# Optimization experiments

Hardware: AMD Instinct MI355X
Metric: run time of the kernel (lower is better)

## Reference

```python
import jax, jax.numpy as jnp
from jax import lax

D_MODEL = 2048
BATCH = 2
SEQ = 16384
DEPTH = 4
DEC_BATCH = 32
DEC_SEQ = 16
PAST_LEN = 1024

CHUNK = 64
LEFT_CHUNKS = 8
BAND_PAST = LEFT_CHUNKS * CHUNK
BAND = BAND_PAST + CHUNK
REL_CLIP = 128
TOK_W = 1024
A_HEADS = 8
A_DIM = 128
B_HEADS = 4
B_DIM = 256
N_MEM_HEADS = 4
MEM_DIM = 128
MEM_W = N_MEM_HEADS * MEM_DIM
IN_W = 3 * TOK_W + MEM_W
N_MEM = 256
D_FF = 3072
SB_BLOCK = 128
N_A_LAYERS = (DEPTH + 1) // 2
N_B_LAYERS = DEPTH // 2
EPS = 1e-6
NEG_INF = -1e30
SB_NEG = -1e4


def _normalize(x):
    x32 = x.astype(jnp.float32)
    r = lax.rsqrt(jnp.mean(x32 * x32, axis=-1, keepdims=True) + EPS)
    return (x32 * r).astype(x.dtype)


def _rms(x, g):
    return (_normalize(x).astype(jnp.float32) * g.astype(jnp.float32)).astype(x.dtype)


def _ffn(x, g, w_in, w_out):
    n = _normalize(x)
    w = g[:, None] * w_in
    a = n @ w[:, :D_FF]
    b = n @ w[:, D_FF:]
    return (jax.nn.silu(a) * b) @ (0.5 * w_out)


def _project(x, g, w_in, heads, dim):
    B, T, _ = x.shape
    n = _normalize(x)
    w = g[:, None] * w_in
    q = (n @ w[:, :TOK_W]).reshape(B, T, heads, dim)
    k = (n @ w[:, TOK_W:2 * TOK_W]).reshape(B, T, heads, dim)
    v = (n @ w[:, 2 * TOK_W:3 * TOK_W]).reshape(B, T, heads, dim)
    qm = (n @ w[:, 3 * TOK_W:]).reshape(B, T, N_MEM_HEADS, MEM_DIM)
    return q, k, v, qm


def _merge(tok, mo, w_out):
    B, T = tok.shape[:2]
    return jnp.concatenate([tok.reshape(B, T, TOK_W), mo.reshape(B, T, MEM_W)], axis=-1) @ w_out


def _mem_kv(mem, g, w_kv, k_gain):
    B, M, _ = mem.shape
    kv = _normalize(mem) @ (g[:, None] * w_kv)
    mk = _rms(kv[..., :MEM_W].reshape(B, M, N_MEM_HEADS, MEM_DIM), k_gain)
    mv = kv[..., MEM_W:].reshape(B, M, N_MEM_HEADS, MEM_DIM)
    return mk, mv


def _mem_attn(qm, q_gain, mk, mv):
    q = _rms(qm, q_gain) * (MEM_DIM ** -0.5)
    s = jnp.einsum('bqhd,bmhd->bhqm', q, mk).astype(jnp.float32)
    p = jax.nn.softmax(s, axis=-1).astype(mv.dtype)
    return jnp.einsum('bhqm,bmhd->bqhd', p, mv)


def _band_bias(rel_bias, q_pos, k_pos):
    rel = jnp.clip(q_pos[:, None] - k_pos[None, :], -REL_CLIP, REL_CLIP) + REL_CLIP
    qc = q_pos // CHUNK
    kc = k_pos // CHUNK
    valid = (k_pos[None, :] >= 0) & (kc[None, :] <= qc[:, None]) & (kc[None, :] >= qc[:, None] - LEFT_CHUNKS)
    return jnp.where(valid[None], rel_bias[:, rel].astype(jnp.float32), NEG_INF)


def _band_core(q, k, v, bias):
    s = jnp.einsum('bqhd,bkhd->bhqk', q, k).astype(jnp.float32) + bias[None]
    p = jax.nn.softmax(s, axis=-1).astype(v.dtype)
    return jnp.einsum('bhqk,bkhd->bqhd', p, v)


def _band_prompt(q, k, v, rel_bias):
    B, T, H, Dh = q.shape
    pad = ((0, 0), (BAND_PAST, 0), (0, 0), (0, 0))
    k_pad = jnp.pad(k, pad)
    v_pad = jnp.pad(v, pad)
    bias0 = _band_bias(rel_bias, BAND_PAST + jnp.arange(CHUNK), jnp.arange(BAND))

    def one_chunk(c):
        start = c * CHUNK
        q_c = lax.dynamic_slice_in_dim(q, start, CHUNK, axis=1)
        k_c = lax.dynamic_slice_in_dim(k_pad, start, BAND, axis=1)
        v_c = lax.dynamic_slice_in_dim(v_pad, start, BAND, axis=1)
        k_pos = start - BAND_PAST + jnp.arange(BAND)
        bias = bias0 + jnp.where(k_pos >= 0, 0.0, NEG_INF)[None, None, :]
        return _band_core(q_c, k_c, v_c, bias)

    out = lax.map(one_chunk, jnp.arange(T // CHUNK))
    return jnp.moveaxis(out, 0, 1).reshape(B, T, H, Dh)


def _sb_attend(q, kp, vp, kd, vd, diag_mask):
    f32 = jnp.float32
    zd = jnp.where(diag_mask[None, None], jnp.einsum('bqhd,bkhd->bhqk', q, kd).astype(f32), SB_NEG)
    td = zd.shape[-1]
    u_d = (jnp.arange(td)[:, None] >= jnp.arange(td)[None, :]).astype(f32)
    loc_d = jnp.log1p(jnp.exp(zd)) @ u_d
    out = jnp.einsum('bhqk,bkhd->bqhd', jnp.exp(zd - loc_d).astype(vd.dtype), vd)
    n = kp.shape[1]
    if n:
        zo = jnp.einsum('bqhd,bnkhd->bhqnk', q, kp).astype(f32)
        u = (jnp.arange(SB_BLOCK)[:, None] >= jnp.arange(SB_BLOCK)[None, :]).astype(f32)
        loc_o = jnp.einsum('bhqnk,kj->bhqnj', jnp.log1p(jnp.exp(zo)), u)
        later = (jnp.arange(n)[:, None] > jnp.arange(n)[None, :]).astype(f32)
        aft = jnp.einsum('bhqm,mn->bhqn', loc_o[..., 0], later) + loc_d[..., 0:1]
        w = jnp.exp(zo - loc_o - aft[..., None]).astype(vp.dtype)
        out = out + jnp.einsum('bhqnk,bnkhd->bqhd', w, vp)
    return out


def _sb_prompt(q, k, v):
    B, T, H, Dh = q.shape
    mask = jnp.arange(SB_BLOCK)[None, :] < jnp.arange(SB_BLOCK)[:, None]
    outs = []
    for i in range(T // SB_BLOCK):
        lo, hi = i * SB_BLOCK, (i + 1) * SB_BLOCK
        kp = k[:, :lo].reshape(B, i, SB_BLOCK, H, Dh)
        vp = v[:, :lo].reshape(B, i, SB_BLOCK, H, Dh)
        outs.append(_sb_attend(q[:, lo:hi], kp, vp, k[:, lo:hi], v[:, lo:hi], mask))
    return jnp.concatenate(outs, axis=1)


def setup_inputs(seed: int = 0) -> dict:
    key = jax.random.key(seed)
    ks = jax.random.split(key, 32)
    f32 = jnp.float32
    a_cache = min(BAND_PAST, PAST_LEN)
    nrm = lambda k, shape, scale=1.0: jax.random.normal(k, shape, f32) * scale
    gain = lambda k, shape: 1.0 + 0.02 * jax.random.normal(k, shape, f32)
    return {
        'x_prompt': nrm(ks[0], (BATCH, SEQ, D_MODEL)),
        'x_sample': nrm(ks[1], (DEC_BATCH, DEC_SEQ, D_MODEL)),
        'mem_prompt': nrm(ks[2], (BATCH, N_MEM, D_MODEL)),
        'cache_a_k': nrm(ks[3], (N_A_LAYERS, DEC_BATCH, a_cache, A_HEADS, A_DIM)),
        'cache_a_v': nrm(ks[4], (N_A_LAYERS, DEC_BATCH, a_cache, A_HEADS, A_DIM)),
        'cache_b_k': nrm(ks[5], (N_B_LAYERS, DEC_BATCH, PAST_LEN, B_HEADS, B_DIM)),
        'cache_b_v': nrm(ks[6], (N_B_LAYERS, DEC_BATCH, PAST_LEN, B_HEADS, B_DIM)),
        'cache_mem_k': nrm(ks[7], (DEPTH, DEC_BATCH, N_MEM, N_MEM_HEADS, MEM_DIM)),
        'cache_mem_v': nrm(ks[8], (DEPTH, DEC_BATCH, N_MEM, N_MEM_HEADS, MEM_DIM)),
        'ffn1_norm': gain(ks[9], (DEPTH, D_MODEL)),
        'ffn1_w_in': nrm(ks[10], (DEPTH, D_MODEL, 2 * D_FF), D_MODEL ** -0.5),
        'ffn1_w_out': nrm(ks[11], (DEPTH, D_FF, D_MODEL), D_FF ** -0.5),
        'attn_norm': gain(ks[12], (DEPTH, D_MODEL)),
        'w_in': nrm(ks[13], (DEPTH, D_MODEL, IN_W), D_MODEL ** -0.5),
        'w_out': nrm(ks[14], (DEPTH, TOK_W + MEM_W, D_MODEL), (TOK_W + MEM_W) ** -0.5),
        'a_q_gain': gain(ks[15], (N_A_LAYERS, A_DIM)),
        'a_k_gain': gain(ks[16], (N_A_LAYERS, A_DIM)),
        'a_rel_bias': nrm(ks[17], (N_A_LAYERS, A_HEADS, 2 * REL_CLIP + 1), 0.1),
        'mem_norm': gain(ks[18], (DEPTH, D_MODEL)),
        'w_mem_kv': nrm(ks[19], (DEPTH, D_MODEL, 2 * MEM_W), D_MODEL ** -0.5),
        'mem_q_gain': gain(ks[20], (DEPTH, MEM_DIM)),
        'mem_k_gain': gain(ks[21], (DEPTH, MEM_DIM)),
        'ffn2_norm': gain(ks[22], (DEPTH, D_MODEL)),
        'ffn2_w_in': nrm(ks[23], (DEPTH, D_MODEL, 2 * D_FF), D_MODEL ** -0.5),
        'ffn2_w_out': nrm(ks[24], (DEPTH, D_FF, D_MODEL), D_FF ** -0.5),
    }


def reference(x_prompt, x_sample, mem_prompt, cache_a_k, cache_a_v, cache_b_k, cache_b_v,
              cache_mem_k, cache_mem_v, ffn1_norm, ffn1_w_in, ffn1_w_out, attn_norm, w_in, w_out,
              a_q_gain, a_k_gain, a_rel_bias, mem_norm, w_mem_kv, mem_q_gain, mem_k_gain,
              ffn2_norm, ffn2_w_in, ffn2_w_out):
    past = cache_b_k.shape[2]
    a_cache = cache_a_k.shape[2]
    n_dec, t_s = x_sample.shape[0], x_sample.shape[1]
    a_keep = min(BAND_PAST, x_prompt.shape[1])
    q_pos_s = past + jnp.arange(t_s)
    k_pos_a_s = jnp.concatenate([jnp.arange(past - a_cache, past), q_pos_s])
    sb_mask_s = jnp.arange(t_s)[None, :] < jnp.arange(t_s)[:, None]

    x_p, x_s = x_prompt, x_sample
    a_k_p, a_v_p, b_k_p, b_v_p, m_k_p, m_v_p = [], [], [], [], [], []
    a_k_s, a_v_s, b_k_s, b_v_s = [], [], [], []
    for l in range(DEPTH):
        j = l // 2
        x_p = x_p + _ffn(x_p, ffn1_norm[l], ffn1_w_in[l], ffn1_w_out[l])
        x_s = x_s + _ffn(x_s, ffn1_norm[l], ffn1_w_in[l], ffn1_w_out[l])
        if l % 2 == 0:
            qp, kp, vp, qmp = _project(x_p, attn_norm[l], w_in[l], A_HEADS, A_DIM)
            qs, ks_, vs, qms = _project(x_s, attn_norm[l], w_in[l], A_HEADS, A_DIM)
            qp, kp = _rms(qp, a_q_gain[j]) * (A_DIM ** -0.5), _rms(kp, a_k_gain[j])
            qs, ks_ = _rms(qs, a_q_gain[j]) * (A_DIM ** -0.5), _rms(ks_, a_k_gain[j])
            tok_p = _band_prompt(qp, kp, vp, a_rel_bias[j])
            k_all = jnp.concatenate([cache_a_k[j], ks_], axis=1)
            v_all = jnp.concatenate([cache_a_v[j], vs], axis=1)
            tok_s = _band_core(qs, k_all, v_all, _band_bias(a_rel_bias[j], q_pos_s, k_pos_a_s))
            a_k_p.append(kp[:, kp.shape[1] - a_keep:])
            a_v_p.append(vp[:, vp.shape[1] - a_keep:])
            a_k_s.append(ks_)
            a_v_s.append(vs)
        else:
            qp, kp, vp, qmp = _project(x_p, attn_norm[l], w_in[l], B_HEADS, B_DIM)
            qs, ks_, vs, qms = _project(x_s, attn_norm[l], w_in[l], B_HEADS, B_DIM)
            tok_p = _sb_prompt(qp * (B_DIM ** -0.5), kp, vp)
            kc = cache_b_k[j].reshape(n_dec, past // SB_BLOCK, SB_BLOCK, B_HEADS, B_DIM)
            vc = cache_b_v[j].reshape(n_dec, past // SB_BLOCK, SB_BLOCK, B_HEADS, B_DIM)
            tok_s = _sb_attend(qs * (B_DIM ** -0.5), kc, vc, ks_, vs, sb_mask_s)
            b_k_p.append(kp)
            b_v_p.append(vp)
            b_k_s.append(ks_)
            b_v_s.append(vs)
        mk_p, mv_p = _mem_kv(mem_prompt, mem_norm[l], w_mem_kv[l], mem_k_gain[l])
        m_k_p.append(mk_p)
        m_v_p.append(mv_p)
        mo_p = _mem_attn(qmp, mem_q_gain[l], mk_p, mv_p)
        mo_s = _mem_attn(qms, mem_q_gain[l], cache_mem_k[l], cache_mem_v[l])
        x_p = x_p + _merge(tok_p, mo_p, w_out[l])
        x_s = x_s + _merge(tok_s, mo_s, w_out[l])
        x_p = x_p + _ffn(x_p, ffn2_norm[l], ffn2_w_in[l], ffn2_w_out[l])
        x_s = x_s + _ffn(x_s, ffn2_norm[l], ffn2_w_in[l], ffn2_w_out[l])

    return (x_p, x_s,
            jnp.stack(a_k_p), jnp.stack(a_v_p), jnp.stack(b_k_p), jnp.stack(b_v_p),
            jnp.stack(m_k_p), jnp.stack(m_v_p),
            jnp.stack(a_k_s), jnp.stack(a_v_s), jnp.stack(b_k_s), jnp.stack(b_v_s))
```

## Files before the change

kernel.hip:

```cpp
#include <hip/hip_runtime.h>
#include <cstdio>
#include <cstdint>
#include <cstring>
#ifndef MK_MULTI
#define MK_MULTI 0
#endif
#ifndef SB_EARLY
#define SB_EARLY 1
#endif
namespace pg8 {
#define PG8_LAS __attribute__((address_space(3)))
typedef unsigned short bf16_t;
typedef short bf16x8 __attribute__((ext_vector_type(8)));
typedef float f32x4 __attribute__((ext_vector_type(4)));
typedef unsigned u32x4 __attribute__((ext_vector_type(4)));
constexpr int BM = 256, BK = 64, HALF = 128, HTB = HALF * BK * 2  , STAGE_BYTES = 8 * HTB, NXCD = 8, WGM = 8;

__host__ __device__ __forceinline__ int lds_byte(int r, int c) { const int st = (r >> 4) * 2 + (c >> 5), rr = r & 15, cc = c & 31, ob = rr * 64 + cc * 2; return st * 1024 + (ob ^ (((ob >> 9) & 1) << 5)); }
__host__ __device__ __forceinline__ void stage_rc(int b, int& R, int& C) { const int st = b / 1024, sb = b % 1024, swz = sb ^ (((sb >> 9) & 1) << 5); R = (st >> 1) * 16 + swz / 64; C = (st & 1) * 32 + (swz % 64) / 2; }
__host__ __device__ __forceinline__ int perm32(int rho) { const int n = rho >> 4, i = rho & 15; return 8 * (i >> 2) + 4 * n + (i & 3); }

struct Unit { int pm, pn; };
struct Gemm { const bf16_t* A; const bf16_t* Bt; int M, N, K; };

struct StaticOrder {
    int nM, nN, nwg, G, c;
    __host__ __device__ void init(int M, int N, int G_, int c_) { nM = M / BM; nN = N / BM; nwg = nM * nN; G = G_; c = c_; }
    __host__ __device__ bool next(int i, Unit& u) const {
        const long L = (long)i * G + c; if (L >= nwg) return false;
        int wgid = (int)L; { const int q = nwg / NXCD, r = nwg % NXCD, xcd = wgid % NXCD, off = wgid / NXCD; wgid = (xcd < r ? xcd * (q + 1) : r * (q + 1) + (xcd - r) * q) + off; }
        const int nig = WGM * nN, gid = wgid / nig, fm = gid * WGM, gsz = (nM - fm) < WGM ? (nM - fm) : WGM;
        u.pm = fm + ((wgid % nig) % gsz); u.pn = (wgid % nig) / gsz; return true;
    }
    __device__ __forceinline__ void a_ready(const Unit&) const {}
    __device__ __forceinline__ void done(const Unit&) const {}
};

__device__ __forceinline__ unsigned cvt_pk_bf16(float lo, float hi) { unsigned r; asm volatile("v_cvt_pk_bf16_f32 %0, %1, %2" : "=v"(r) : "v"(lo), "v"(hi)); return r; }
typedef float f32x2 __attribute__((ext_vector_type(2)));
template <class Epi, class Sched, bool ALIGN_EPI = false, bool SP2 = false>
__device__ __forceinline__ void gemm_phase(PG8_LAS unsigned char* lds, const Gemm g, const Sched& S, const Epi& E) {
// ... 378 lines not shown
template <bool F32> __device__ __forceinline__ bf16x8 ld8(const char* rowp, int col) {
    if constexpr (F32) { const f32x4 a = *(const f32x4*)(rowp + (size_t)col * 4), b = *(const f32x4*)(rowp + (size_t)col * 4 + 16);
        u32x4 w; w.x = pkbf(a.x, a.y); w.y = pkbf(a.z, a.w); w.z = pkbf(b.x, b.y); w.w = pkbf(b.z, b.w); return __builtin_bit_cast(bf16x8, w); }
    else return *(const bf16x8*)(rowp + (size_t)col * 2);
}
template <int HD, int QB> __device__ __forceinline__ void load_q(bf16x8 (&qf)[QB][HD / 32], const bf16* q  , int fr, int fq) {
#pragma unroll
    for (int qb = 0; qb < QB; ++qb)
#pragma unroll
        for (int ks = 0; ks < HD / 32; ++ks) qf[qb][ks] = *(const bf16x8*)(q + (size_t)(16 * qb + fr) * QKVW + 32 * ks + 8 * fq);
}
template <int HD, int QB, bool F32> __device__ __forceinline__ void qk_tile(f32x4 (&s)[2][QB], const bf16x8 (&qf)[QB][HD / 32], const char* kbase, size_t pitchB, int key0, int kmax, int fr, int fq) {
#pragma unroll
    for (int u = 0; u < 2; ++u) {
        int row = key0 + 16 * u + fr; row = row < kmax ? row : kmax;
        const char* rp = kbase + (size_t)row * pitchB;
        bf16x8 kf[HD / 32];
#pragma unroll
        for (int ks = 0; ks < HD / 32; ++ks) kf[ks] = ld8<F32>(rp, 32 * ks + 8 * fq);
#pragma unroll
        for (int qb = 0; qb < QB; ++qb) { f32x4 a = {0.f, 0.f, 0.f, 0.f};
#pragma unroll
            for (int ks = 0; ks < HD / 32; ++ks) a = MFMA16(kf[ks], qf[qb][ks], a);
            s[u][qb] = a; }
    }
}
template <int HD, bool F32> __device__ __forceinline__ void stage_v(LAS char* vt, const char* vbase, size_t pitchB, int key0, int kmax, int lane) {
    constexpr int CPR = HD / 8, PITCH = HD * 2 + 32;
#pragma unroll
    for (int i = 0; i < 32 * CPR / 64; ++i) { const int n = lane + 64 * i, row = n / CPR, ch = n % CPR; int grow = key0 + row; grow = grow < kmax ? grow : kmax;
        const bf16x8 v = ld8<F32>(vbase + (size_t)grow * pitchB, ch * 8);
        *(LAS bf16x8*)(vt + row * PITCH + ch * 16) = v; }
}
template <int HD, int QB> __device__ __forceinline__ void pv_tile(f32x4 (&o)[HD / 16][QB], const bf16x8 (&pf)[QB], const LAS char* vt, int lane) {
    constexpr int PITCH = HD * 2 + 32;
    const int fq = lane >> 4, q = (lane & 15) >> 2, p = lane & 3;
    const LAS char* base = vt + (4 * fq + q) * PITCH + p * 8;
#pragma unroll
    for (int c = 0; c < HD / 16; ++c) {
        const s16x4 lo = vtr(base + c * 32), hi = vtr(base + 16 * PITCH + c * 32);
        const bf16x8 vf = __builtin_shufflevector(lo, hi, 0, 1, 2, 3, 4, 5, 6, 7);
#pragma unroll
        for (int qb = 0; qb < QB; ++qb) o[c][qb] = MFMA16(vf, pf[qb], o[c][qb]);
    }
}
__device__ __forceinline__ bf16x8 pack8(const f32x4& a, const f32x4& b) { u32x4 w; w.x = pkbf(a.x, a.y); w.y = pkbf(a.z, a.w); w.z = pkbf(b.x, b.y); w.w = pkbf(b.z, b.w); return __builtin_bit_cast(bf16x8, w); }

template <int HD, int QB> __device__ __forceinline__ void softmax_step(f32x4 (&s)[2][QB], const unsigned (&vmask)[QB], float (&m)[QB], float (&l)[QB], f32x4 (&o)[HD / 16][QB], bf16x8 (&pf)[QB]) {
#pragma unroll
    for (int qb = 0; qb < QB; ++qb) {
        float mx = -1e30f;
#pragma unroll
        for (int u = 0; u < 2; ++u)
#pragma unroll
            for (int i = 0; i < 4; ++i) { const bool ok = (vmask[qb] >> (4 * u + i)) & 1u; s[u][qb][i] = ok ? s[u][qb][i] : -1e30f; mx = fmaxf(mx, s[u][qb][i]); }
        mx = fmaxf(mx, __shfl_xor(mx, 16)); mx = fmaxf(mx, __shfl_xor(mx, 32));
        const float mn = fmaxf(m[qb], mx), alpha = fexp(m[qb] - mn);
        float ps = 0.f;
#pragma unroll
        for (int u = 0; u < 2; ++u)
#pragma unroll
            for (int i = 0; i < 4; ++i) { const bool ok = (vmask[qb] >> (4 * u + i)) & 1u; const float p = ok ? fexp(s[u][qb][i] - mn) : 0.f; s[u][qb][i] = p; ps += p; }
        l[qb] = l[qb] * alpha + ps; m[qb] = mn;
#pragma unroll
        for (int c = 0; c < HD / 16; ++c) o[c][qb] *= alpha;
        pf[qb] = pack8(s[0][qb], s[1][qb]);
    }
}
// ... 8 lines not shown
        const float T = suf[u][0], t1 = __shfl_xor(T, 16), t2 = __shfl_xor(T, 32), t3 = __shfl_xor(T, 48);
        later[u] = ((fq ^ 1) > fq ? t1 : 0.f) + ((fq ^ 2) > fq ? t2 : 0.f) + ((fq ^ 3) > fq ? t3 : 0.f);
        tot[u] = (T + t1) + (t2 + t3);
    }
    f32x4 w[2];
#pragma unroll
    for (int i = 0; i < 4; ++i) {
        const bool ok1 = (vmask >> (4 + i)) & 1u, ok0 = (vmask >> i) & 1u;
        w[1][i] = ok1 ? fexp(s[1][0][i] - (R + later[1] + suf[1][i])) : 0.f;
        w[0][i] = ok0 ? fexp(s[0][0][i] - (R + tot[1] + later[0] + suf[0][i])) : 0.f;
    }
    R += tot[0] + tot[1];
    pf = pack8(w[0], w[1]);
}
template <int HD, int QB> __device__ __forceinline__ void store_o(const f32x4 (&o)[HD / 16][QB], const float (&inv)[QB], bf16* ao  , int nq, int fr, int fq) {
    asm volatile("" : "+v"(fr), "+v"(fq));
#pragma unroll
    for (int qb = 0; qb < QB; ++qb)
#pragma unroll
        for (int c = 0; c < HD / 16; ++c) { const f32x4 x = o[c][qb] * inv[qb]; u32x2 w; w.x = pkbf(x.x, x.y); w.y = pkbf(x.z, x.w);
            if (16 * qb + fr < nq) *(u32x2*)(ao + (size_t)(16 * qb + fr) * AOW + 16 * c + 4 * fq) = w; }
}

template <int QB> __device__ __forceinline__ void bias_and_mask(f32x4 (&s)[2][QB], unsigned (&vmask)[QB], const float* relb, int qpos0, int key0, int nvalid, int kpos, int fr, int fq) {
#pragma unroll
    for (int qb = 0; qb < QB; ++qb) { unsigned vm = 0u;
#pragma unroll
        for (int u = 0; u < 2; ++u)
#pragma unroll
            for (int i = 0; i < 4; ++i) { const int kk = key0 + 16 * u + 4 * fq + i; if (kk < nvalid) vm |= 1u << (4 * u + i);
                if (relb) { int rel = (qpos0 + 16 * qb + fr) - (kpos + kk); rel = rel < -128 ? -128 : (rel > 128 ? 128 : rel); s[u][qb][i] += relb[rel + 128]; } }
        vmask[qb] = vm; }
}
template <int QB, bool SEG1>
__device__ __forceinline__ void softmax_item(const bf16* q, int qpos0, bf16* ao,
                                             const char* k1, const char* v1, size_t pitch1, int n1, int kpos1,
                                             const char* k2, const char* v2, size_t pitch2, int k2lo, int k2hi, int n2, int kpos2,
                                             const float* relb, LAS char* vt, int lane) {
    constexpr int HD = 128;
    const int fr = lane & 15, fq = lane >> 4;
    bf16x8 qf[QB][HD / 32]; load_q<HD, QB>(qf, q, fr, fq);
    f32x4 o[HD / 16][QB]; float m[QB], l[QB];
#pragma unroll
    for (int qb = 0; qb < QB; ++qb) { m[qb] = -1e30f; l[qb] = 0.f;
#pragma unroll
        for (int c = 0; c < HD / 16; ++c) o[c][qb] = (f32x4){0.f, 0.f, 0.f, 0.f}; }
    f32x4 s[2][QB]; bf16x8 pf[QB]; unsigned vmask[QB];
    if constexpr (SEG1) {
        for (int key0 = 0; key0 < n1; key0 += 32) {
            qk_tile<HD, QB, true>(s, qf, k1, pitch1, key0, n1 - 1, fr, fq);
            stage_v<HD, true>(vt, v1, pitch1, key0, n1 - 1, lane);
            bias_and_mask<QB>(s, vmask, relb, qpos0, key0, n1, kpos1, fr, fq);
            softmax_step<HD, QB>(s, vmask, m, l, o, pf);
            pv_tile<HD, QB>(o, pf, vt, lane);
        }
    }
    for (int key0 = k2lo; key0 < k2hi; key0 += 32) {
        qk_tile<HD, QB, false>(s, qf, k2, pitch2, key0, n2 - 1, fr, fq);
        stage_v<HD, false>(vt, v2, pitch2, key0, n2 - 1, lane);
        bias_and_mask<QB>(s, vmask, relb, qpos0, key0, n2, kpos2, fr, fq);
        softmax_step<HD, QB>(s, vmask, m, l, o, pf);
        pv_tile<HD, QB>(o, pf, vt, lane);
    }
    float inv[QB];
#pragma unroll
    for (int qb = 0; qb < QB; ++qb) { float t = l[qb]; t += __shfl_xor(t, 16); t += __shfl_xor(t, 32); inv[qb] = 1.0f / t; }
    store_o<HD, QB>(o, inv, ao, 16 * QB, fr, fq);
}

template <bool SEG1>
__device__ __forceinline__ void stick_item(const bf16* q, int q0, bf16* ao,
                                           const char* k1, const char* v1, size_t pitch1, int n1,
                                           const char* k2, const char* v2, size_t pitch2, int n2,
                                           LAS char* vt, int lane) {
    constexpr int HD = 256;
    const int fr = lane & 15, fq = lane >> 4;
    bf16x8 qf[1][HD / 32]; load_q<HD, 1>(qf, q, fr, fq);
    f32x4 o[HD / 16][1];
#pragma unroll
    for (int c = 0; c < HD / 16; ++c) o[c][0] = (f32x4){0.f, 0.f, 0.f, 0.f};
    float R = 0.f; f32x4 s[2][1]; bf16x8 pf[1]; bool done = false;
    for (int key0 = (q0 >> 5) << 5; key0 >= 0; key0 -= 32) {
        qk_tile<HD, 1, false>(s, qf, k2, pitch2, key0, n2 - 1, fr, fq);
        stage_v<HD, false>(vt, v2, pitch2, key0, n2 - 1, lane);
        unsigned vm = 0u;
#pragma unroll
        for (int u = 0; u < 2; ++u)
#pragma unroll
            for (int i = 0; i < 4; ++i) { const int kk = key0 + 16 * u + 4 * fq + i; if (kk < n2 && kk < q0 + fr) vm |= 1u << (4 * u + i); }
        stick_step(s, vm, R, pf[0], fq);
        pv_tile<HD, 1>(o, pf, vt, lane);
#if SB_EARLY
        if (__all(R > 110.0f)) { done = true; break; }
#endif
    }
    if constexpr (SEG1) {
        if (!done) for (int key0 = n1 - 32; key0 >= 0; key0 -= 32) {
            qk_tile<HD, 1, true>(s, qf, k1, pitch1, key0, n1 - 1, fr, fq);
            stage_v<HD, true>(vt, v1, pitch1, key0, n1 - 1, lane);
            stick_step(s, 0xffu, R, pf[0], fq);
// ... 31 lines not shown
__device__ __forceinline__ void p0_row(const float* xrow, bf16* orow, float* ssq_row, int norm, int lane) {
    const f32x4* xr = (const f32x4*)xrow + lane;
    f32x4 v[8]; float s = 0.f;
#pragma unroll
    for (int j = 0; j < 8; ++j) { v[j] = xr[64 * j]; s += dot4(v[j]); }
    s = wave_sum(s);
    const float sc = norm ? __builtin_amdgcn_rsqf(s * (1.0f / DM) + EPS) : 1.0f;
    u32x2* o8 = (u32x2*)orow + lane;
#pragma unroll
    for (int j = 0; j < 8; ++j) { u32x2 w; w.x = pkbf(v[j].x * sc, v[j].y * sc); w.y = pkbf(v[j].z * sc, v[j].w * sc); o8[64 * j] = w; }
    if (ssq_row && lane < 8) ssq_row[lane] = lane == 0 ? s : 0.f;
}

struct Params { const float* in[25]; float* out; unsigned char* ws; int ph_lo, ph_hi, bar_idx, pad; };
__global__ void __launch_bounds__(512, 2) fwd(Params P) {
    extern __shared__ __attribute__((aligned(16))) unsigned char lds_raw[];
    LAS unsigned char* lds = (LAS unsigned char*)lds_raw;
    const int tid = threadIdx.x, lane = tid & 63, wave = __builtin_amdgcn_readfirstlane(tid >> 6);
    const int G = gridDim.x, gw = blockIdx.x * 8 + wave, NGW = G * 8;
    unsigned char* ws = P.ws; float* out = P.out;
    volatile LAS unsigned* MISC = (volatile LAS unsigned*)(lds + MISC_OFF);
    if (tid < 32) MISC[tid] = 0u;
    __syncthreads();
    unsigned* ctl = (unsigned*)(ws + WS_CTL);
    XcdBarrier bar; bar.bar = ctl + 4096; bar.x = 0; bar.st = nullptr;
    if (!MK_MULTI) bar = xcd_barrier_post(ctl + 4096, MISC + 8);
    const int lo = P.ph_lo, hi = P.ph_hi;
#define IN(k) (lo <= (k) && (k) < hi)
#define SEAM(k) do { if (IN(k) && IN((k) + 1)) xcd_barrier(bar); } while (0)
    bf16* XB = (bf16*)(ws + WS_XB); bf16* HB = (bf16*)(ws + WS_H); bf16* QKV = (bf16*)(ws + WS_QKV); bf16* AO = (bf16*)(ws + WS_AO); bf16* MKV = (bf16*)(ws + WS_MKV);
    float* SSQ = (float*)(ws + WS_SSQ);
    LAS float* TAB1 = (LAS float*)(lds + TAB1_OFF); LAS float* TAB2 = (LAS float*)(lds + TAB2_OFF);

    if (IN(0)) {
        LAS float* scr = (LAS float*)(lds + wave * 16384);
        constexpr int I_U = (DM / 64) * (2 * DFF / 32), I_D = (DFF / 64) * (DM / 32), I_IN = (DM / 64) * (QKVW / 32), I_MK = (DM / 64) * (1024 / 32), I_O = (AOW / 64) * (DM / 32);
        constexpr int I_LAYER = 2 * I_U + 2 * I_D + I_IN + I_MK + I_O, I_W = NLAYER * I_LAYER, I_ALL = I_W + MRX;
        for (int it = gw; it < I_ALL; it += NGW) {
            if (it < I_W) {
                const int l = it / I_LAYER; int r = it % I_LAYER;
                bf16* LW = (bf16*)(ws + WS_W + (size_t)l * LW_SIZE);
                if (r < I_U) { p0_transpose_item(P.in[10] + (size_t)l * DM * 2 * DFF, DM, 2 * DFF, (bf16*)((char*)LW + LW_1U), P.in[9] + l * DM, 1.0f, 1, scr, r, lane); continue; } r -= I_U;
                if (r < I_D) { p0_transpose_item(P.in[11] + (size_t)l * DFF * DM, DFF, DM, (bf16*)((char*)LW + LW_1D), nullptr, 0.5f, 0, scr, r, lane); continue; } r -= I_D;
                if (r < I_IN) { p0_transpose_item(P.in[13] + (size_t)l * DM * QKVW, DM, QKVW, (bf16*)((char*)LW + LW_IN), P.in[12] + l * DM, 1.0f, 0, scr, r, lane); continue; } r -= I_IN;
                if (r < I_MK) { p0_transpose_item(P.in[19] + (size_t)l * DM * 1024, DM, 1024, (bf16*)((char*)LW + LW_IN) + (size_t)QKVW * DM, P.in[18] + l * DM, 1.0f, 0, scr, r, lane); continue; } r -= I_MK;
                if (r < I_O) { p0_transpose_item(P.in[14] + (size_t)l * AOW * DM, AOW, DM, (bf16*)((char*)LW + LW_O), nullptr, 1.0f, 0, scr, r, lane); continue; } r -= I_O;
                if (r < I_U) { p0_transpose_item(P.in[23] + (size_t)l * DM * 2 * DFF, DM, 2 * DFF, (bf16*)((char*)LW + LW_2U), P.in[22] + l * DM, 1.0f, 1, scr, r, lane); continue; } r -= I_U;
                p0_transpose_item(P.in[24] + (size_t)l * DFF * DM, DFF, DM, (bf16*)((char*)LW + LW_2D), nullptr, 0.5f, 0, scr, r, lane);
            } else {
                const int m = it - I_W;
                const float* src = m < NP ? P.in[0] + (size_t)m * DM : m < MR ? P.in[1] + (size_t)(m - NP) * DM : P.in[2] + (size_t)(m - MR) * DM;
                p0_row(src, XB + (size_t)m * DM, m < MR ? SSQ + (size_t)m * 8 : nullptr, m >= MR, lane);
            }
        }
    }
    if (IN(0) && blockIdx.x == 0) {
        float* gd = (float*)(ws + WS_DBG);
        for (int i = tid; i < NLAYER * 512; i += 512) { const int l = i >> 9, k = (i >> 7) & 3, d = i & 127;
            gd[i] = k == 0 ? P.in[15][(l >> 1) * 128 + d] : k == 1 ? P.in[16][(l >> 1) * 128 + d] : k == 2 ? P.in[20][l * 128 + d] : P.in[21][l * 128 + d]; }
    }
    SEAM(0);

    for (int l = 0; l < NLAYER; ++l) {
        const int pb = 1 + 7 * l, e = l & 1, j = l >> 1;
        if (hi <= pb || lo >= pb + 7) continue;
        const char* LW = (const char*)(ws + WS_W + (size_t)l * LW_SIZE);
        float* ssqA = SSQ + (size_t)e * SSQ_BUF; float* ssqB = SSQ + (size_t)(1 - e) * SSQ_BUF;
        if (IN(pb + 0)) {
            pg8::Gemm g{XB, (const bf16*)(LW + LW_1U), MR, 2 * DFF, DM}; pg8::StaticOrder S; int bx = blockIdx.x; asm volatile("" : "+s"(bx)); S.init(MR, 2 * DFF, G, bx);
            EpiSwiGLU E{HB, ssqA};
            pg8::gemm_phase<EpiSwiGLU, pg8::StaticOrder, true, true>(lds, g, S, E);
        }
        SEAM(pb + 0);
        if (IN(pb + 1)) {
            pg8::Gemm g{HB, (const bf16*)(LW + LW_1D), MR, DM, DFF}; pg8::StaticOrder S; int bx = blockIdx.x; asm volatile("" : "+s"(bx)); S.init(MR, DM, G, bx);
            EpiResid E{l == 0 ? P.in[0] : out, l == 0 ? P.in[1] : out + (size_t)NP * DM, out, XB, ssqB, TAB1};
            pg8::gemm_phase<EpiResid, pg8::StaticOrder, true, true>(lds, g, S, E);
        }
        SEAM(pb + 1);
        if (IN(pb + 2)) {
            pg8::Gemm g{XB, (const bf16*)(LW + LW_IN), MRX, INW, DM}; G3Order S; int bx = blockIdx.x; asm volatile("" : "+s"(bx)); S.init(G, bx);
            EpiQKV E{QKV, MKV + (size_t)l * NMR * 1024, ssqB, (const float*)(ws + WS_DBG) + l * 512, out, l, TAB2};
            pg8::gemm_phase<EpiQKV, G3Order, true, true>(lds, g, S, E);
        }
        SEAM(pb + 2);
        if (IN(pb + 3)) {
            int lane_ = lane; asm volatile("" : "+v"(lane_)); __builtin_assume(lane_ >= 0 && lane_ < 64);
            const int lane = lane_;
            LAS char* vt = (LAS char*)lds + wave * VT_STRIDE;
            const bf16* mkv = MKV + (size_t)l * NMR * 1024;
            if (!e) {
                const float* relb = P.in[17] + (size_t)j * 8 * 257;
                for (int it = gw; it < NB * 8 * (SEQ / 32); it += NGW) {
                    const int qblk = it % (SEQ / 32), h = (it / (SEQ / 32)) % 8, b = it / (8 * (SEQ / 32));
                    const int q0 = qblk * 32, qc = q0 >> 6, klo = (qc >= 8 ? qc - 8 : 0) * 64, khi = qc * 64 + 64;
                    const bf16* rowb = QKV + (size_t)b * SEQ * QKVW;
                    att::softmax_item<2, false>(rowb + (size_t)q0 * QKVW + h * 128, q0, AO + (size_t)(b * SEQ + q0) * AOW + h * 128,
                                                nullptr, nullptr, 0, 0, 0,
                                                (const char*)(rowb + TOKW + h * 128), (const char*)(rowb + 2 * TOKW + h * 128), (size_t)QKVW * 2, klo, khi, SEQ, 0,
                                                relb + h * 257, vt, lane);
                }
                for (int it = gw; it < DBAT * 8; it += NGW) {
                    const int h = it % 8, sb = it / 8;
                    const bf16* rowb = QKV + (size_t)(NP + sb * DSEQ) * QKVW;
                    const float* ck = P.in[3] + ((size_t)(j * DBAT + sb) * ACACHE) * TOKW + h * 128; const float* cv = P.in[4] + ((size_t)(j * DBAT + sb) * ACACHE) * TOKW + h * 128;
                    att::softmax_item<1, true>(rowb + h * 128, PAST, AO + (size_t)(NP + sb * DSEQ) * AOW + h * 128,
                                               (const char*)ck, (const char*)cv, (size_t)TOKW * 4, ACACHE, PAST - ACACHE,
                                               (const char*)(rowb + TOKW + h * 128), (const char*)(rowb + 2 * TOKW + h * 128), (size_t)QKVW * 2, 0, 32, DSEQ, PAST,
                                               relb + h * 257, vt, lane);
                }
            } else {
                constexpr int NIT = NB * 4 * (SEQ / 16);
                for (int r = 0; r * NGW < NIT; ++r) {
                    const int p = (r & 1) ? (r + 1) * NGW - 1 - gw : r * NGW + gw; if (p >= NIT) continue;
                    const int qi = (SEQ / 16) - 1 - p / 8, bh = p % 8, b = bh >> 2, h = bh & 3, q0 = qi * 16;
                    const bf16* rowb = QKV + (size_t)b * SEQ * QKVW;
                    att::stick_item<false>(rowb + (size_t)q0 * QKVW + h * 256, q0, AO + (size_t)(b * SEQ + q0) * AOW + h * 256,
                                           nullptr, nullptr, 0, 0,
                                           (const char*)(rowb + TOKW + h * 256), (const char*)(rowb + 2 * TOKW + h * 256), (size_t)QKVW * 2, SEQ, vt, lane);
                }
                for (int it = gw; it < DBAT * 4; it += NGW) {
                    const int h = it % 4, sb = it / 4;
                    const bf16* rowb = QKV + (size_t)(NP + sb * DSEQ) * QKVW;
                    const float* ck = P.in[5] + ((size_t)(j * DBAT + sb) * PAST) * TOKW + h * 256; const float* cv = P.in[6] + ((size_t)(j * DBAT + sb) * PAST) * TOKW + h * 256;
                    att::stick_item<true>(rowb + h * 256, 0, AO + (size_t)(NP + sb * DSEQ) * AOW + h * 256,
                                          (const char*)ck, (const char*)cv, (size_t)TOKW * 4, PAST,
                                          (const char*)(rowb + TOKW + h * 256), (const char*)(rowb + 2 * TOKW + h * 256), (size_t)QKVW * 2, DSEQ, vt, lane);
                }
            }
            for (int it = gw; it < NB * 4 * (SEQ / 32); it += NGW) {
                const int qblk = it % (SEQ / 32), h = (it / (SEQ / 32)) % 4, b = it / (4 * (SEQ / 32)), q0 = qblk * 32;
                const bf16* kb = mkv + (size_t)b * NMEM * 1024 + h * 128;
                att::softmax_item<2, false>(QKV + (size_t)(b * SEQ + q0) * QKVW + 3 * TOKW + h * 128, 0, AO + (size_t)(b * SEQ + q0) * AOW + TOKW + h * 128,
                                            nullptr, nullptr, 0, 0, 0,
                                            (const char*)kb, (const char*)(kb + MEMW), (size_t)1024 * 2, 0, NMEM, NMEM, 0, nullptr, vt, lane);
            }
            for (int it = gw; it < DBAT * 4; it += NGW) {
                const int h = it % 4, sb = it / 4;
                const float* ck = P.in[7] + ((size_t)(l * DBAT + sb) * NMEM) * MEMW + h * 128; const float* cv = P.in[8] + ((size_t)(l * DBAT + sb) * NMEM) * MEMW + h * 128;
                att::softmax_item<1, true>(QKV + (size_t)(NP + sb * DSEQ) * QKVW + 3 * TOKW + h * 128, 0, AO + (size_t)(NP + sb * DSEQ) * AOW + TOKW + h * 128,
                                           (const char*)ck, (const char*)cv, (size_t)MEMW * 4, NMEM, 0,
                                           nullptr, nullptr, 0, 0, 0, 1, 0, nullptr, vt, lane);
            }
        }
        SEAM(pb + 3);
        if (IN(pb + 4)) {
            pg8::Gemm g{AO, (const bf16*)(LW + LW_O), MR, DM, AOW}; pg8::StaticOrder S; int bx = blockIdx.x; asm volatile("" : "+s"(bx)); S.init(MR, DM, G, bx);
            EpiResid E{out, out + (size_t)NP * DM, out, XB, ssqA, TAB1};
            pg8::gemm_phase<EpiResid, pg8::StaticOrder, true, true>(lds, g, S, E);
        }
        SEAM(pb + 4);
        if (IN(pb + 5)) {
            pg8::Gemm g{XB, (const bf16*)(LW + LW_2U), MR, 2 * DFF, DM}; pg8::StaticOrder S; int bx = blockIdx.x; asm volatile("" : "+s"(bx)); S.init(MR, 2 * DFF, G, bx);
            EpiSwiGLU E{HB, ssqA};
            pg8::gemm_phase<EpiSwiGLU, pg8::StaticOrder, true, true>(lds, g, S, E);
        }
        SEAM(pb + 5);
        if (IN(pb + 6)) {
            pg8::Gemm g{HB, (const bf16*)(LW + LW_2D), MR, DM, DFF}; pg8::StaticOrder S; int bx = blockIdx.x; asm volatile("" : "+s"(bx)); S.init(MR, DM, G, bx);
            EpiResid E{out, out + (size_t)NP * DM, out, XB, ssqB, TAB1};
            pg8::gemm_phase<EpiResid, pg8::StaticOrder, true, true>(lds, g, S, E);
        }
        SEAM(pb + 6);
    }
#undef IN
#undef SEAM
}

extern "C" void kernel_launch(void* const* d_in, const int* in_sizes, int n_in, void* d_out, int out_size, void* d_ws, size_t ws_size, hipStream_t stream) {
    static int grid = 0;
    if (grid == 0) {
        if (n_in != 25 || (size_t)out_size != O_END || ws_size < WS_END) { fprintf(stderr, "kernel_launch: unexpected shapes (n_in %d out %d ws %zu)\n", n_in, out_size, ws_size); grid = -1; return; }
        int dev = 0, cus = 0, per_cu = 0;
        if (hipGetDevice(&dev) != hipSuccess || hipDeviceGetAttribute(&cus, hipDeviceAttributeMultiprocessorCount, dev) != hipSuccess) { grid = -1; return; }
        if (hipFuncSetAttribute((const void*)fwd, hipFuncAttributeMaxDynamicSharedMemorySize, LDS_BYTES) != hipSuccess) { fprintf(stderr, "kernel_launch: hipFuncSetAttribute failed\n"); grid = -1; return; }
// ... 15 lines not shown
```

Before: 16.07 ms.

## Share band/memory attention K/V tiles across workgroup waves and split decode keys

Prompt band attention and prompt memory attention now run at workgroup level. Each of the 8 waves takes 32 queries of a 256-query block, while K/V chunks of 64 keys are double-buffered in LDS with register prefetch, and the relative-position bias table sits in LDS. Previously each wave streamed K/V from global memory for its own 32 queries, so this cuts repeated global traffic. Decode band and memory attention split the keys across 4 waves and merge partial softmax state through LDS (flash-decoding style). This adds block-level barriers, more LDS use, and hardcoded LDS offsets. It also adds DUP_* duplicate-run macros for timing experiments, which are off by default.

```diff
diff --git a/kernel.hip b/kernel.hip
--- a/kernel.hip
+++ b/kernel.hip
@@ -7,6 +7,21 @@
 #endif
 #ifndef SB_EARLY
 #define SB_EARLY 1
+#endif
+#ifndef DUP_P0
+#define DUP_P0 0
+#endif
+#ifndef DUP_G1
+#define DUP_G1 0
+#endif
+#ifndef DUP_G3
+#define DUP_G3 0
+#endif
+#ifndef DUP_ATTA
+#define DUP_ATTA 0
+#endif
+#ifndef DUP_ATTB
+#define DUP_ATTB 0
 #endif
 namespace pg8 {
 #define PG8_LAS __attribute__((address_space(3)))
@@ -451,8 +466,7 @@
         const bf16x8 v = ld8<F32>(vbase + (size_t)grow * pitchB, ch * 8);
         *(LAS bf16x8*)(vt + row * PITCH + ch * 16) = v; }
 }
-template <int HD, int QB> __device__ __forceinline__ void pv_tile(f32x4 (&o)[HD / 16][QB], const bf16x8 (&pf)[QB], const LAS char* vt, int lane) {
-    constexpr int PITCH = HD * 2 + 32;
+template <int HD, int QB, int PITCH = HD * 2 + 32> __device__ __forceinline__ void pv_tile(f32x4 (&o)[HD / 16][QB], const bf16x8 (&pf)[QB], const LAS char* vt, int lane) {
     const int fq = lane >> 4, q = (lane & 15) >> 2, p = lane & 3;
     const LAS char* base = vt + (4 * fq + q) * PITCH + p * 8;
 #pragma unroll
@@ -527,13 +541,14 @@
                 if (relb) { int rel = (qpos0 + 16 * qb + fr) - (kpos + kk); rel = rel < -128 ? -128 : (rel > 128 ? 128 : rel); s[u][qb][i] += relb[rel + 128]; } }
         vmask[qb] = vm; }
 }
-template <int QB, bool SEG1>
+template <int QB, bool SEG1, int NSPLIT>
 __device__ __forceinline__ void softmax_item(const bf16* q, int qpos0, bf16* ao,
-                                             const char* k1, const char* v1, size_t pitch1, int n1, int kpos1,
+                                             const char* k1, const char* v1, size_t pitch1, int k1lo, int k1hi, int n1, int kpos1,
                                              const char* k2, const char* v2, size_t pitch2, int k2lo, int k2hi, int n2, int kpos2,
-                                             const float* relb, LAS char* vt, int lane) {
+                                             const float* relb, LAS char* lds0, int wave, int lane) {
     constexpr int HD = 128;
     const int fr = lane & 15, fq = lane >> 4;
+    LAS char* vt = lds0 + wave * VT_STRIDE;
     bf16x8 qf[QB][HD / 32]; load_q<HD, QB>(qf, q, fr, fq);
     f32x4 o[HD / 16][QB]; float m[QB], l[QB];
 #pragma unroll
@@ -542,7 +557,7 @@
         for (int c = 0; c < HD / 16; ++c) o[c][qb] = (f32x4){0.f, 0.f, 0.f, 0.f}; }
     f32x4 s[2][QB]; bf16x8 pf[QB]; unsigned vmask[QB];
     if constexpr (SEG1) {
-        for (int key0 = 0; key0 < n1; key0 += 32) {
+        for (int key0 = k1lo; key0 < k1hi; key0 += 32) {
             qk_tile<HD, QB, true>(s, qf, k1, pitch1, key0, n1 - 1, fr, fq);
             stage_v<HD, true>(vt, v1, pitch1, key0, n1 - 1, lane);
             bias_and_mask<QB>(s, vmask, relb, qpos0, key0, n1, kpos1, fr, fq);
@@ -557,10 +572,115 @@
         softmax_step<HD, QB>(s, vmask, m, l, o, pf);
         pv_tile<HD, QB>(o, pf, vt, lane);
     }
+#pragma unroll
+    for (int qb = 0; qb < QB; ++qb) { float t = l[qb]; t += __shfl_xor(t, 16); t += __shfl_xor(t, 32); l[qb] = t; }
+    if constexpr (NSPLIT > 1) {
+        static_assert(QB == 1, "split items are 16-query items");
+        LAS f32x4* po = (LAS f32x4*)(vt + 9216);
+#pragma unroll
+        for (int c = 0; c < HD / 16; ++c) po[c * 64 + lane] = o[c][0];
+        { LAS float* ml = (LAS float*)(lds0 + 139264 + 512 * wave); ml[lane] = m[0]; ml[64 + lane] = l[0]; }
+        __syncthreads();
+        if ((wave % NSPLIT) == 0) {
+            float mk[NSPLIT], lk[NSPLIT], M = -1e30f;
+#pragma unroll
+            for (int k = 0; k < NSPLIT; ++k) { const LAS float* ml = (const LAS float*)(lds0 + 139264 + 512 * (wave + k)); mk[k] = ml[lane]; lk[k] = ml[64 + lane]; M = fmaxf(M, mk[k]); }
+            float L = 0.f;
+#pragma unroll
+            for (int k = 0; k < NSPLIT; ++k) { mk[k] = fexp(mk[k] - M); L += lk[k] * mk[k]; }
+#pragma unroll
+            for (int c = 0; c < HD / 16; ++c) { f32x4 a = {0.f, 0.f, 0.f, 0.f};
+#pragma unroll
+                for (int k = 0; k < NSPLIT; ++k) a += ((const LAS f32x4*)(lds0 + (wave + k) * VT_STRIDE + 9216))[c * 64 + lane] * mk[k];
+                o[c][0] = a; }
+            const float inv[1] = {1.0f / L};
+            store_o<HD, 1>(o, inv, ao, 16, fr, fq);
+        }
+        __syncthreads();
+    } else {
+        float inv[QB];
+#pragma unroll
+        for (int qb = 0; qb < QB; ++qb) inv[qb] = 1.0f / l[qb];
+        store_o<HD, QB>(o, inv, ao, 16 * QB, fr, fq);
+    }
+}
+
+constexpr int BPITCH = 272, BK_BYTES = 64 * BPITCH;
+template <int QB> __device__ __forceinline__ void qk_tile_lds(f32x4 (&s)[2][QB], const bf16x8 (&qf)[QB][4], const LAS char* kt, int fr, int fq) {
+#pragma unroll
+    for (int u = 0; u < 2; ++u) {
+        const LAS char* rp = kt + (16 * u + fr) * BPITCH + 16 * fq;
+        bf16x8 kf[4];
+#pragma unroll
+        for (int ks = 0; ks < 4; ++ks) kf[ks] = *(const LAS bf16x8*)(rp + 64 * ks);
+#pragma unroll
+        for (int qb = 0; qb < QB; ++qb) { f32x4 a = {0.f, 0.f, 0.f, 0.f};
+#pragma unroll
+            for (int ks = 0; ks < 4; ++ks) a = MFMA16(kf[ks], qf[qb][ks], a);
+            s[u][qb] = a; }
+    }
+}
+template <bool BAND>
+__device__ __forceinline__ void softmax_block(const bf16* q  , bf16* ao, const char* kbase, const char* vbase, size_t pitchB,
+                                              int kc_lo, int kc_hi  , int c0  , const float* relb, LAS char* lds, int tid) {
+    constexpr int HD = 128, QB = 2;
+    const int lane = tid & 63, wave = __builtin_amdgcn_readfirstlane(tid >> 6), fr = lane & 15, fq = lane >> 4;
+    const int srow = tid >> 4, sch = tid & 15;
+    bf16x8 pk[2], pw[2];
+#define SB_ISSUE(kc) do { _Pragma("unroll") for (int i_ = 0; i_ < 2; ++i_) { const size_t go_ = (size_t)((kc) * 64 + srow + 32 * i_) * pitchB + sch * 16; \
+        pk[i_] = *(const bf16x8*)(kbase + go_); pw[i_] = *(const bf16x8*)(vbase + go_); } } while (0)
+#define SB_WRITE(buf) do { _Pragma("unroll") for (int i_ = 0; i_ < 2; ++i_) { const int lo_ = (srow + 32 * i_) * BPITCH + sch * 16; \
+        *(LAS bf16x8*)(lds + (buf) * BK_BYTES + lo_) = pk[i_]; *(LAS bf16x8*)(lds + (2 + (buf)) * BK_BYTES + lo_) = pw[i_]; } } while (0)
+    SB_ISSUE(kc_lo);
+    LAS float* bt = (LAS float*)(lds + 4 * BK_BYTES);
+    if (BAND) for (int i = tid; i < 257; i += 512) bt[i] = relb[i];
+    bf16x8 qf[QB][4]; load_q<HD, QB>(qf, q + (size_t)(32 * wave) * QKVW, fr, fq);
+    f32x4 o[HD / 16][QB]; float m[QB], l[QB];
+#pragma unroll
+    for (int qb = 0; qb < QB; ++qb) { m[qb] = -1e30f; l[qb] = 0.f;
+#pragma unroll
+        for (int c = 0; c < HD / 16; ++c) o[c][qb] = (f32x4){0.f, 0.f, 0.f, 0.f}; }
+    SB_WRITE(0);
+    __syncthreads();
+    const int cw = c0 + (wave >> 1), qp0 = c0 * 64 + 32 * wave;
+    const unsigned vall[QB] = {0xffu, 0xffu};
+    for (int kc = kc_lo; kc < kc_hi; ++kc) {
+        const int buf = (kc - kc_lo) & 1;
+        if (kc + 1 < kc_hi) SB_ISSUE(kc + 1);
+        if (!BAND || (kc >= cw - 8 && kc <= cw)) {
+#pragma unroll
+            for (int sub = 0; sub < 2; ++sub) {
+                f32x4 s[2][QB]; bf16x8 pf[QB];
+                qk_tile_lds<QB>(s, qf, lds + buf * BK_BYTES + sub * 32 * BPITCH, fr, fq);
+                if (BAND) {
+                    const int kp0 = kc * 64 + sub * 32;
+                    if (qp0 - (kp0 + 31) >= 128) { const float bfar = bt[256];
+#pragma unroll
+                        for (int qb = 0; qb < QB; ++qb)
+#pragma unroll
+                            for (int u = 0; u < 2; ++u) s[u][qb] += bfar;
+                    } else {
+#pragma unroll
+                        for (int qb = 0; qb < QB; ++qb)
+#pragma unroll
+                            for (int u = 0; u < 2; ++u)
+#pragma unroll
+                                for (int i = 0; i < 4; ++i) { int rel = (qp0 + 16 * qb + fr) - (kp0 + 16 * u + 4 * fq + i); rel = rel < -128 ? -128 : (rel > 128 ? 128 : rel); s[u][qb][i] += bt[rel + 128]; }
+                    }
+                }
+                softmax_step<HD, QB>(s, vall, m, l, o, pf);
+                pv_tile<HD, QB, BPITCH>(o, pf, lds + (2 + buf) * BK_BYTES + sub * 32 * BPITCH, lane);
+            }
+        }
+        if (kc + 1 < kc_hi) SB_WRITE(buf ^ 1);
+        __syncthreads();
+    }
+#undef SB_ISSUE
+#undef SB_WRITE
     float inv[QB];
 #pragma unroll
     for (int qb = 0; qb < QB; ++qb) { float t = l[qb]; t += __shfl_xor(t, 16); t += __shfl_xor(t, 32); inv[qb] = 1.0f / t; }
-    store_o<HD, QB>(o, inv, ao, 16 * QB, fr, fq);
+    store_o<HD, QB>(o, inv, ao + (size_t)(32 * wave) * AOW, 32, fr, fq);
 }
 
 template <bool SEG1>
@@ -658,7 +778,7 @@
     float* SSQ = (float*)(ws + WS_SSQ);
     LAS float* TAB1 = (LAS float*)(lds + TAB1_OFF); LAS float* TAB2 = (LAS float*)(lds + TAB2_OFF);
 
-    if (IN(0)) {
+    for (int rep = 0; rep < 1 + DUP_P0; ++rep) if (IN(0)) {
         LAS float* scr = (LAS float*)(lds + wave * 16384);
         constexpr int I_U = (DM / 64) * (2 * DFF / 32), I_D = (DFF / 64) * (DM / 32), I_IN = (DM / 64) * (QKVW / 32), I_MK = (DM / 64) * (1024 / 32), I_O = (AOW / 64) * (DM / 32);
         constexpr int I_LAYER = 2 * I_U + 2 * I_D + I_IN + I_MK + I_O, I_W = NLAYER * I_LAYER, I_ALL = I_W + MRX;
@@ -692,7 +812,7 @@
         if (hi <= pb || lo >= pb + 7) continue;
         const char* LW = (const char*)(ws + WS_W + (size_t)l * LW_SIZE);
         float* ssqA = SSQ + (size_t)e * SSQ_BUF; float* ssqB = SSQ + (size_t)(1 - e) * SSQ_BUF;
-        if (IN(pb + 0)) {
+        for (int rep = 0; rep < 1 + DUP_G1; ++rep) if (IN(pb + 0)) {
             pg8::Gemm g{XB, (const bf16*)(LW + LW_1U), MR, 2 * DFF, DM}; pg8::StaticOrder S; int bx = blockIdx.x; asm volatile("" : "+s"(bx)); S.init(MR, 2 * DFF, G, bx);
             EpiSwiGLU E{HB, ssqA};
             pg8::gemm_phase<EpiSwiGLU, pg8::StaticOrder, true, true>(lds, g, S, E);
@@ -704,36 +824,34 @@
             pg8::gemm_phase<EpiResid, pg8::StaticOrder, true, true>(lds, g, S, E);
         }
         SEAM(pb + 1);
-        if (IN(pb + 2)) {
+        for (int rep = 0; rep < 1 + DUP_G3; ++rep) if (IN(pb + 2)) {
             pg8::Gemm g{XB, (const bf16*)(LW + LW_IN), MRX, INW, DM}; G3Order S; int bx = blockIdx.x; asm volatile("" : "+s"(bx)); S.init(G, bx);
             EpiQKV E{QKV, MKV + (size_t)l * NMR * 1024, ssqB, (const float*)(ws + WS_DBG) + l * 512, out, l, TAB2};
             pg8::gemm_phase<EpiQKV, G3Order, true, true>(lds, g, S, E);
         }
         SEAM(pb + 2);
-        if (IN(pb + 3)) {
-            int lane_ = lane; asm volatile("" : "+v"(lane_)); __builtin_assume(lane_ >= 0 && lane_ < 64);
-            const int lane = lane_;
+        for (int rep = 0; rep < 1 + (e ? DUP_ATTB : DUP_ATTA); ++rep) if (IN(pb + 3)) {
+            int tid_ = threadIdx.x; asm volatile("" : "+v"(tid_)); __builtin_assume(tid_ >= 0 && tid_ < 512);
+            const int tid = tid_, lane = tid_ & 63;
             LAS char* vt = (LAS char*)lds + wave * VT_STRIDE;
             const bf16* mkv = MKV + (size_t)l * NMR * 1024;
             if (!e) {
                 const float* relb = P.in[17] + (size_t)j * 8 * 257;
-                for (int it = gw; it < NB * 8 * (SEQ / 32); it += NGW) {
-                    const int qblk = it % (SEQ / 32), h = (it / (SEQ / 32)) % 8, b = it / (8 * (SEQ / 32));
-                    const int q0 = qblk * 32, qc = q0 >> 6, klo = (qc >= 8 ? qc - 8 : 0) * 64, khi = qc * 64 + 64;
+                for (int it = blockIdx.x; it < NB * 8 * (SEQ / 256); it += G) {
+                    const int qb = it % (SEQ / 256), h = (it / (SEQ / 256)) % 8, b = it / (8 * (SEQ / 256)), c0 = qb * 4;
                     const bf16* rowb = QKV + (size_t)b * SEQ * QKVW;
-                    att::softmax_item<2, false>(rowb + (size_t)q0 * QKVW + h * 128, q0, AO + (size_t)(b * SEQ + q0) * AOW + h * 128,
-                                                nullptr, nullptr, 0, 0, 0,
-                                                (const char*)(rowb + TOKW + h * 128), (const char*)(rowb + 2 * TOKW + h * 128), (size_t)QKVW * 2, klo, khi, SEQ, 0,
-                                                relb + h * 257, vt, lane);
+                    att::softmax_block<true>(rowb + (size_t)(qb * 256) * QKVW + h * 128, AO + (size_t)(b * SEQ + qb * 256) * AOW + h * 128,
+                                             (const char*)(rowb + TOKW + h * 128), (const char*)(rowb + 2 * TOKW + h * 128), (size_t)QKVW * 2,
+                                             c0 >= 8 ? c0 - 8 : 0, c0 + 4, c0, relb + h * 257, (LAS char*)lds, tid);
                 }
-                for (int it = gw; it < DBAT * 8; it += NGW) {
-                    const int h = it % 8, sb = it / 8;
+                for (int it0 = blockIdx.x * 2; it0 < DBAT * 8; it0 += G * 2) {
+                    const int it = it0 + (wave >> 2), sp = wave & 3, h = it % 8, sb = it / 8;
                     const bf16* rowb = QKV + (size_t)(NP + sb * DSEQ) * QKVW;
                     const float* ck = P.in[3] + ((size_t)(j * DBAT + sb) * ACACHE) * TOKW + h * 128; const float* cv = P.in[4] + ((size_t)(j * DBAT + sb) * ACACHE) * TOKW + h * 128;
-                    att::softmax_item<1, true>(rowb + h * 128, PAST, AO + (size_t)(NP + sb * DSEQ) * AOW + h * 128,
-                                               (const char*)ck, (const char*)cv, (size_t)TOKW * 4, ACACHE, PAST - ACACHE,
-                                               (const char*)(rowb + TOKW + h * 128), (const char*)(rowb + 2 * TOKW + h * 128), (size_t)QKVW * 2, 0, 32, DSEQ, PAST,
-                                               relb + h * 257, vt, lane);
+                    att::softmax_item<1, true, 4>(rowb + h * 128, PAST, AO + (size_t)(NP + sb * DSEQ) * AOW + h * 128,
+                                                  (const char*)ck, (const char*)cv, (size_t)TOKW * 4, sp * 128, sp * 128 + 128, ACACHE, PAST - ACACHE,
+                                                  (const char*)(rowb + TOKW + h * 128), (const char*)(rowb + 2 * TOKW + h * 128), (size_t)QKVW * 2, 0, sp == 3 ? 32 : 0, DSEQ, PAST,
+                                                  relb + h * 257, (LAS char*)lds, wave, lane);
                 }
             } else {
                 constexpr int NIT = NB * 4 * (SEQ / 16);
@@ -754,19 +872,19 @@
                                           (const char*)(rowb + TOKW + h * 256), (const char*)(rowb + 2 * TOKW + h * 256), (size_t)QKVW * 2, DSEQ, vt, lane);
                 }
             }
-            for (int it = gw; it < NB * 4 * (SEQ / 32); it += NGW) {
-                const int qblk = it % (SEQ / 32), h = (it / (SEQ / 32)) % 4, b = it / (4 * (SEQ / 32)), q0 = qblk * 32;
+            __syncthreads();
+            for (int it = blockIdx.x; it < NB * 4 * (SEQ / 256); it += G) {
+                const int qb = it % (SEQ / 256), h = (it / (SEQ / 256)) % 4, b = it / (4 * (SEQ / 256));
                 const bf16* kb = mkv + (size_t)b * NMEM * 1024 + h * 128;
-                att::softmax_item<2, false>(QKV + (size_t)(b * SEQ + q0) * QKVW + 3 * TOKW + h * 128, 0, AO + (size_t)(b * SEQ + q0) * AOW + TOKW + h * 128,
-                                            nullptr, nullptr, 0, 0, 0,
-                                            (const char*)kb, (const char*)(kb + MEMW), (size_t)1024 * 2, 0, NMEM, NMEM, 0, nullptr, vt, lane);
+                att::softmax_block<false>(QKV + (size_t)(b * SEQ + qb * 256) * QKVW + 3 * TOKW + h * 128, AO + (size_t)(b * SEQ + qb * 256) * AOW + TOKW + h * 128,
+                                          (const char*)kb, (const char*)(kb + MEMW), (size_t)1024 * 2, 0, NMEM / 64, 0, nullptr, (LAS char*)lds, tid);
             }
-            for (int it = gw; it < DBAT * 4; it += NGW) {
-                const int h = it % 4, sb = it / 4;
+            for (int it0 = blockIdx.x * 2; it0 < DBAT * 4; it0 += G * 2) {
+                const int it = it0 + (wave >> 2), sp = wave & 3, h = it % 4, sb = it / 4;
                 const float* ck = P.in[7] + ((size_t)(l * DBAT + sb) * NMEM) * MEMW + h * 128; const float* cv = P.in[8] + ((size_t)(l * DBAT + sb) * NMEM) * MEMW + h * 128;
-                att::softmax_item<1, true>(QKV + (size_t)(NP + sb * DSEQ) * QKVW + 3 * TOKW + h * 128, 0, AO + (size_t)(NP + sb * DSEQ) * AOW + TOKW + h * 128,
-                                           (const char*)ck, (const char*)cv, (size_t)MEMW * 4, NMEM, 0,
-                                           nullptr, nullptr, 0, 0, 0, 1, 0, nullptr, vt, lane);
+                att::softmax_item<1, true, 4>(QKV + (size_t)(NP + sb * DSEQ) * QKVW + 3 * TOKW + h * 128, 0, AO + (size_t)(NP + sb * DSEQ) * AOW + TOKW + h * 128,
+                                              (const char*)ck, (const char*)cv, (size_t)MEMW * 4, sp * 64, sp * 64 + 64, NMEM, 0,
+                                              nullptr, nullptr, 0, 0, 0, 1, 0, nullptr, (LAS char*)lds, wave, lane);
             }
         }
         SEAM(pb + 3);
```

After: 14.88 ms. 7.4% less time.
